# Performance work log

Measured on AMD Instinct MI355X. Metric: run time of the kernel, lower is better.

Reference implementation:

```python
import math
import jax
import jax.numpy as jnp
from jax import lax
import numpy as np

D_MODEL = 1024
BATCH = 4
SEQ = 4096
DEPTH = 4

GRID_W = 64
CTX_LEN = 256
EPS = 1e-6
N_BRANCH = 3
BRANCH_W = D_MODEL // 2
N_MOD = 9
D_FF = ((8 * D_MODEL // 3 + 255) // 256) * 256
CONV_W = 4
CONV_LEFT = 2
ML_HEADS = 4
ML_DV = BRANCH_W // ML_HEADS
ML_DK = ML_DV // 2
ML_QK = ML_HEADS * ML_DK
ML_V = BRANCH_W
ML_CHUNK = 64
LRU_WIDTH = BRANCH_W
LRU_BLOCKS = 8
LRU_BLOCK = LRU_WIDTH // LRU_BLOCKS
LRU_C = 8.0
DN_HEADS = 4
DN_DV = BRANCH_W // DN_HEADS
DN_DK = DN_DV
DN_K = DN_HEADS * DN_DK
DN_V = BRANCH_W
DN_CHUNK = 64
IN_WIDTHS = (ML_QK, ML_QK, ML_V, ML_V, 4 * ML_HEADS,
             LRU_WIDTH, LRU_WIDTH,
             DN_K, DN_K, DN_V, DN_V, 4 * DN_HEADS,
             N_BRANCH * D_MODEL)
D_IN = sum(IN_WIDTHS)


def rmsnorm(x, g):
    x32 = x.astype(jnp.float32)
    y = x32 * lax.rsqrt(jnp.mean(x32 * x32, axis=-1, keepdims=True) + EPS)
    return (y * g.astype(jnp.float32)).astype(x.dtype)


def l2norm(x):
    x32 = x.astype(jnp.float32)
    return (x32 * lax.rsqrt(jnp.sum(x32 * x32, axis=-1, keepdims=True) + EPS)).astype(x.dtype)


def modulate(x, g, shift, scale):
    return rmsnorm(x, g) * (1 + scale) + shift


def centred_conv(x, w):
    L = x.shape[1]
    xp = jnp.pad(x, ((0, 0), (CONV_LEFT, CONV_W - 1 - CONV_LEFT), (0, 0)))
    return sum(xp[:, j:j + L] * w[j] for j in range(CONV_W))


def to_chunks(a, T):
    B, L = a.shape[:2]
    return jnp.moveaxis(a.reshape((B, L // T, T) + a.shape[2:]), 1, 0)


def from_chunks(a):
    nc, B, T = a.shape[:3]
    return jnp.moveaxis(a, 0, 1).reshape((B, nc * T) + a.shape[3:])


def to_colmajor(a):
    B, S = a.shape[:2]
    rows = S // GRID_W
    a = a.reshape((B, rows, GRID_W) + a.shape[2:])
    return jnp.swapaxes(a, 1, 2).reshape((B, S) + a.shape[3:])


def from_colmajor(a):
    B, S = a.shape[:2]
    rows = S // GRID_W
    a = a.reshape((B, GRID_W, rows) + a.shape[2:])
    return jnp.swapaxes(a, 1, 2).reshape((B, S) + a.shape[3:])


def bidir_prefix(scan_fn, ctx_f, ctx_b, lat_f, lat_b, init):
    flip = lambda t: tuple(jnp.flip(a, axis=1) for a in t)
    st_f, yc_f = scan_fn(ctx_f, init)
    _, yl_f = scan_fn(lat_f, st_f)
    st_b, yc_b = scan_fn(flip(ctx_b), init)
    _, yl_b = scan_fn(flip(lat_b), st_b)
    return yc_f + jnp.flip(yc_b, axis=1), yl_f + jnp.flip(yl_b, axis=1)


def mlstm_scan(inp, state):
    dtype = inp[0].dtype
    q, k, v, ig, fg = (a.astype(jnp.float32) for a in inp)
    T = ML_CHUNK
    causal = jnp.tril(jnp.ones((T, T), dtype=bool))

    def step(carry, blk):
        C, n, m = carry
        qc, kc, vc, ic, fc = blk
        b = jnp.cumsum(jax.nn.log_sigmoid(fc), axis=1)
        logD = b[:, :, None, :] - b[:, None, :, :] + ic[:, None, :, :]
        logD = jnp.where(causal[None, :, :, None], logD, -jnp.inf)
        inter = b + m[:, None, :]
        m_t = jnp.maximum(inter, jnp.max(logD, axis=2))
        w_in = jnp.exp(inter - m_t)
        s = jnp.einsum('bthd,bshd->btsh', qc, kc) * jnp.exp(logD - m_t[:, :, None, :])
        num = jnp.einsum('btsh,bshv->bthv', s, vc) + w_in[..., None] * jnp.einsum('bthd,bhdv->bthv', qc, C)
        den = jnp.sum(s, axis=2) + w_in * jnp.einsum('bthd,bhd->bth', qc, n)
        h = num / jnp.maximum(jnp.abs(den), jnp.exp(-m_t))[..., None]
        bT = b[:, -1]
        log_ws = bT[:, None, :] - b + ic
        m_new = jnp.maximum(bT + m, jnp.max(log_ws, axis=1))
        ws = jnp.exp(log_ws - m_new[:, None, :])
        dec = jnp.exp(bT + m - m_new)
        C = dec[..., None, None] * C + jnp.einsum('bth,bthd,bthv->bhdv', ws, kc, vc)
        n = dec[..., None] * n + jnp.einsum('bth,bthd->bhd', ws, kc)
        return (C, n, m_new), h

    state, h = lax.scan(step, state, tuple(to_chunks(a, T) for a in (q, k, v, ig, fg)))
    return state, from_chunks(h).astype(dtype)


def _mlstm_prep(q, k, v, gt, gate_b):
    B, L, _ = q.shape
    q = q.reshape(B, L, ML_HEADS, ML_DK) * (ML_DK ** -0.5)
    k = k.reshape(B, L, ML_HEADS, ML_DK)
    v = v.reshape(B, L, ML_HEADS, ML_DV)
    gt = gt.reshape(B, L, 4, ML_HEADS) + gate_b
    return (q, k, v, gt[:, :, 0], gt[:, :, 2]), (q, k, v, gt[:, :, 1], gt[:, :, 3])


def _mlstm_out(h, o, norm_g):
    B, L = h.shape[:2]
    h = rmsnorm(h, norm_g.reshape(ML_HEADS, ML_DV)).reshape(B, L, ML_V)
    return h * jax.nn.sigmoid(o)


def mlstm_branch(pc, pl, gate_b, norm_g, with_ctx_out):
    fc, bc = _mlstm_prep(pc[0], pc[1], pc[2], pc[4], gate_b)
    fl, bl = _mlstm_prep(pl[0], pl[1], pl[2], pl[4], gate_b)
    B = pl[0].shape[0]
    init = (jnp.zeros((B, ML_HEADS, ML_DK, ML_DV), jnp.float32),
            jnp.zeros((B, ML_HEADS, ML_DK), jnp.float32),
            jnp.zeros((B, ML_HEADS), jnp.float32))
    hc, hl = bidir_prefix(mlstm_scan, fc, bc, fl, bl, init)
    yc = _mlstm_out(hc, pc[3], norm_g) if with_ctx_out else None
    return yc, _mlstm_out(hl, pl[3], norm_g)


def blockdiag(x, w):
    B, L, C = x.shape
    return jnp.einsum('blni,nij->blnj', x.reshape(B, L, LRU_BLOCKS, LRU_BLOCK), w).reshape(B, L, C)


def lru_scan(inp, h0):
    dtype = inp[1].dtype
    log_a, bx = (a.astype(jnp.float32) for a in inp)
    a = jnp.exp(log_a)
    bx = bx.at[:, 0].add(a[:, 0] * h0)
    comb = lambda l, r: (l[0] * r[0], r[0] * l[1] + r[1])
    _, h = lax.associative_scan(comb, (a, bx), axis=1)
    return h[:, -1], h.astype(dtype)


def _lru_prep(xb, conv_w, conv_b, w_a, b_a, w_x, b_x, lam):
    xc = centred_conv(xb, conv_w) + conv_b

    def direction(d):
        r = jax.nn.sigmoid(blockdiag(xc, w_a[d]) + b_a[d])
        i = jax.nn.sigmoid(blockdiag(xc, w_x[d]) + b_x[d])
        log_a = -LRU_C * jax.nn.softplus(-lam[d]) * r
        return (log_a, jnp.sqrt(-jnp.expm1(2 * log_a)) * (i * xc))

    return direction(0), direction(1)


def lru_branch(pc, pl, conv_w, conv_b, w_a, b_a, w_x, b_x, lam, with_ctx_out):
    fc, bc = _lru_prep(pc[0], conv_w, conv_b, w_a, b_a, w_x, b_x, lam)
    fl, bl = _lru_prep(pl[0], conv_w, conv_b, w_a, b_a, w_x, b_x, lam)
    init = jnp.zeros((pl[0].shape[0], LRU_WIDTH), jnp.float32)
    hc, hl = bidir_prefix(lru_scan, fc, bc, fl, bl, init)
    yc = hc * jax.nn.gelu(pc[1]) if with_ctx_out else None
    return yc, hl * jax.nn.gelu(pl[1])


def gdn_scan(inp, S0):
    dtype = inp[0].dtype
    q, k, v, g, beta = (a.astype(jnp.float32) for a in inp)
    T = DN_CHUNK
    incl = jnp.tril(jnp.ones((T, T), dtype=bool))
    strict = jnp.tril(jnp.ones((T, T), dtype=bool), -1)
    eye = jnp.eye(T, dtype=jnp.float32)

    def step(S, blk):
        qc, kc, vc, gc, bc = blk
        qc, kc, vc = (jnp.swapaxes(a, 1, 2) for a in (qc, kc, vc))
        gc, bc = jnp.swapaxes(gc, 1, 2), jnp.swapaxes(bc, 1, 2)
        G = jnp.cumsum(gc, axis=-1)
        diff = G[..., :, None] - G[..., None, :]
        gam = jnp.where(incl, jnp.exp(jnp.where(incl, diff, 0.0)), 0.0)
        A = jnp.where(strict, bc[..., :, None] * jnp.einsum('bhtd,bhsd->bhts', kc, kc) * gam, 0.0)
        rhs = jnp.concatenate([bc[..., None] * vc, bc[..., None] * kc * jnp.exp(G)[..., None]], axis=-1)
        sol = lax.linalg.triangular_solve(eye + A, rhs, left_side=True, lower=True, unit_diagonal=True)
        u, w = sol[..., :DN_DV], sol[..., DN_DV:]
        vnew = u - jnp.einsum('bhtk,bhkv->bhtv', w, S)
        o = (jnp.exp(G)[..., None] * jnp.einsum('bhtk,bhkv->bhtv', qc, S)
             + jnp.einsum('bhts,bhsv->bhtv', jnp.einsum('bhtk,bhsk->bhts', qc, kc) * gam, vnew))
        GT = G[..., -1]
        S = (jnp.exp(GT)[..., None, None] * S
             + jnp.einsum('bhs,bhsk,bhsv->bhkv', jnp.exp(GT[..., None] - G), kc, vnew))
        return S, jnp.swapaxes(o, 1, 2)

    S, o = lax.scan(step, S0, tuple(to_chunks(a, T) for a in (q, k, v, g, beta)))
    return S, from_chunks(o).astype(dtype)


def _gdn_prep(q, k, v, ba, conv_w, a_log, dt_bias):
    B, L, _ = q.shape
    qkv = jax.nn.silu(centred_conv(jnp.concatenate([q, k, v], axis=-1), conv_w))
    q, k, v = jnp.split(qkv, [DN_K, 2 * DN_K], axis=-1)
    q = l2norm(q.reshape(B, L, DN_HEADS, DN_DK)) * (DN_DK ** -0.5)
    k = l2norm(k.reshape(B, L, DN_HEADS, DN_DK))
    v = v.reshape(B, L, DN_HEADS, DN_DV)
    ba = ba.reshape(B, L, 4, DN_HEADS).astype(jnp.float32)
    beta = jax.nn.sigmoid(ba[:, :, 0:2])
    g = -jnp.exp(a_log.astype(jnp.float32)) * jax.nn.softplus(ba[:, :, 2:4] + dt_bias.astype(jnp.float32))
    return (q, k, v, g[:, :, 0], beta[:, :, 0]), (q, k, v, g[:, :, 1], beta[:, :, 1])


def _gdn_out(o, z, norm_g):
    B, L = o.shape[:2]
    z = z.reshape(B, L, DN_HEADS, DN_DV)
    return (rmsnorm(o, norm_g) * jax.nn.silu(z)).reshape(B, L, DN_V)


def dn_branch(pc, pl, conv_w, a_log, dt_bias, norm_g, with_ctx_out):
    fc, bc = _gdn_prep(pc[0], pc[1], pc[2], pc[4], conv_w, a_log, dt_bias)
    fl, bl = _gdn_prep(to_colmajor(pl[0]), to_colmajor(pl[1]), to_colmajor(pl[2]), to_colmajor(pl[4]),
# ... rest of the reference not shown
```

## Files before the change

### kernel.hip

```cpp
#include <hip/hip_runtime.h>
#include <hip/hip_cooperative_groups.h>
#include <cstdio>
namespace cg = cooperative_groups;

#define LAS __attribute__((address_space(3)))
#define DEVI __device__ __forceinline__
typedef unsigned short bf16_t;
typedef short bf16x8 __attribute__((ext_vector_type(8)));
typedef float f32x4 __attribute__((ext_vector_type(4)));
typedef float f32x2 __attribute__((ext_vector_type(2)));
typedef unsigned u32x4 __attribute__((ext_vector_type(4)));
typedef unsigned u32x2 __attribute__((ext_vector_type(2)));

constexpr int D = 1024, NBATCH = 4, SEQ = 4096, CTXL = 256, DEPTH = 4, DFF = 2816, DINP = 7936;
constexpr int MLAT = NBATCH * SEQ, MTOT = MLAT + NBATCH * CTXL;
constexpr int NCH = 68;
constexpr int C_MLQ = 0, C_MLK = 256, C_MLV = 512, C_MLO = 1024, C_MLG = 1536, C_LRX = 1552, C_LRY = 2064,
              C_DNQ = 2576, C_DNZ = 4112, C_DNBA = 4624, C_GATE = 4640, C_END = 7712;
constexpr float EPS = 1e-6f;

constexpr size_t SZ_WGU = (size_t)2 * DFF * D * 2, SZ_WDN = (size_t)D * DFF * 2;
constexpr size_t WS_MOD = 16384;
constexpr size_t WS_WGU = 1u << 20;
constexpr size_t WS_WDN = WS_WGU + 2 * SZ_WGU;
// ... 135 lines not shown
            PG8_LDA(At, 1, 1); PG8_STAGE(PG8_SA(1, 0), a3, voffA);
            PG8_BAR; PG8_WAIT_L(0); PG8_MMA(1, 0, At, B0); PG8_BAR; PG8_SCHED;
            PG8_STAGE(PG8_SB(1, 1), b3 + hstepB, voffB);
            PG8_WAIT_V(6); PG8_BAR; PG8_MMA(1, 1, At, B1); PG8_BAR;
        }
        E(acc, cur, wr, wc, fr, fq);
        if (!has_next) break;
#pragma unroll
        for (int a = 0; a < 2; ++a)
#pragma unroll
            for (int b = 0; b < 2; ++b)
#pragma unroll
                for (int m = 0; m < 4; ++m)
#pragma unroll
                    for (int n = 0; n < 2; ++n) acc[a][b][m][n] = (f32x4){0.f, 0.f, 0.f, 0.f};
        cur = nxt; cA = nA; cB = nB; ++ui;
    }
    PG8_WAIT_V(0);
    if (wr == 0) PG8_BAR;
    PG8_BAR;
#undef PG8_SA
#undef PG8_SB
#undef PG8_STAGE
#undef PG8_LDA
#undef PG8_LDB
#undef PG8_MMA
#undef PG8_WAIT_V
#undef PG8_WAIT_L
#undef PG8_BAR
#undef PG8_SCHED
#undef PG8_PA
#undef PG8_PB
}

struct EpiF32 {
    static constexpr bool PERM = false;
    float* C; int ldc; int row_base; size_t zstride;
    DEVI void operator()(const f32x4 (&acc)[2][2][4][2], const Unit& u, int wr, int wc, int fr, int fq) const {
        const int row0 = u.pm * BM + wr * 64 + fr - row_base, col0 = u.pn * BM + wc * 32 + 4 * fq;
#pragma unroll
        for (int ai = 0; ai < 2; ++ai)
#pragma unroll
            for (int m = 0; m < 4; ++m) { float* rowp = C + (size_t)u.z * zstride + (size_t)(row0 + ai * HALF + m * 16) * ldc + col0;
#pragma unroll
                for (int bj = 0; bj < 2; ++bj)
#pragma unroll
                    for (int n = 0; n < 2; ++n) *(f32x4*)(rowp + bj * HALF + n * 16) = acc[ai][bj][m][n]; }
    }
};
struct EpiBf16Y {
    static constexpr bool PERM = true;
    bf16_t* O; int ldc;
    DEVI void operator()(const f32x4 (&acc)[2][2][4][2], const Unit& u, int wr, int wc, int fr, int fq) const {
        const int row0 = u.pm * BM + wr * 64 + fr;
#pragma unroll
        for (int bj = 0; bj < 2; ++bj) { const int c0 = u.pn * BM + bj * HALF + wc * 32 + 8 * fq;
#pragma unroll
            for (int ai = 0; ai < 2; ++ai)
#pragma unroll
                for (int m = 0; m < 4; ++m) { float v[8];
#pragma unroll
                    for (int n = 0; n < 2; ++n)
#pragma unroll
                        for (int i = 0; i < 4; ++i) v[n * 4 + i] = acc[ai][bj][m][n][i];
                    *(u32x4*)(O + (size_t)(row0 + ai * HALF + m * 16) * ldc + c0) = pack8(v); } }
    }
};
struct EpiAtomic {
    static constexpr bool PERM = false;
    float* C; int ldc; int row_base;
    DEVI void operator()(const f32x4 (&acc)[2][2][4][2], const Unit& u, int wr, int wc, int fr, int fq) const {
        const int row0 = u.pm * BM + wr * 64 + fr - row_base, col0 = u.pn * BM + wc * 32 + 4 * fq;
#pragma unroll
        for (int ai = 0; ai < 2; ++ai)
#pragma unroll
            for (int m = 0; m < 4; ++m) { float* rowp = C + (size_t)(row0 + ai * HALF + m * 16) * ldc + col0;
#pragma unroll
                for (int bj = 0; bj < 2; ++bj)
#pragma unroll
                    for (int n = 0; n < 2; ++n)
#pragma unroll
                        for (int e = 0; e < 4; ++e) __hip_atomic_fetch_add(rowp + bj * HALF + n * 16 + e, acc[ai][bj][m][n][e], __ATOMIC_RELAXED, __HIP_MEMORY_SCOPE_AGENT); }
    }
};
struct EpiSwiGLU {
    static constexpr bool PERM = false;
    bf16_t* O; int ldc;
    DEVI void operator()(const f32x4 (&acc)[2][2][4][2], const Unit& u, int wr, int wc, int fr, int fq) const {
        const int row0 = u.pm * BM + wr * 64 + fr, col0 = u.pn * 128 + wc * 32 + 8 * fq;
#pragma unroll
        for (int ai = 0; ai < 2; ++ai)
#pragma unroll
            for (int m = 0; m < 4; ++m) {
                float v[8];
#pragma unroll
                for (int bj = 0; bj < 2; ++bj)
#pragma unroll
                    for (int i = 0; i < 4; ++i) { const float gt = acc[ai][bj][m][0][i], up = acc[ai][bj][m][1][i]; v[bj * 4 + i] = silu(gt) * up; }
                *(u32x4*)(O + (size_t)(row0 + ai * HALF + m * 16) * ldc + col0) = pack8(v);
            }
    }
};
struct EpiInProj {
    static constexpr bool PERM = true;
    bf16_t* O; int ldc;
    DEVI void operator()(const f32x4 (&acc)[2][2][4][2], const Unit& u, int wr, int wc, int fr, int fq) const {
        const int row0 = u.pm * BM + wr * 64 + fr;
#pragma unroll
        for (int bj = 0; bj < 2; ++bj) {
            const int c0 = u.pn * BM + bj * HALF + wc * 32 + 8 * fq;
            int kind = 0;
            if (c0 >= C_MLO && c0 < C_MLG) kind = 1; else if (c0 >= C_LRY && c0 < C_DNQ) kind = 2; else if (c0 >= C_DNZ && c0 < C_DNBA) kind = 3; else if (c0 >= C_GATE) kind = 1;
#define INPROJ_STORE(FN) _Pragma("unroll") for (int ai = 0; ai < 2; ++ai) _Pragma("unroll") for (int m = 0; m < 4; ++m) { float v[8]; \
                _Pragma("unroll") for (int n = 0; n < 2; ++n) _Pragma("unroll") for (int i = 0; i < 4; ++i) { const float x = acc[ai][bj][m][n][i]; v[n * 4 + i] = FN; } \
                *(u32x4*)(O + (size_t)(row0 + ai * HALF + m * 16) * ldc + c0) = pack8(v); }
            if (kind == 0) { INPROJ_STORE(x) } else if (kind == 1) { INPROJ_STORE(sigm(x)) } else if (kind == 2) { INPROJ_STORE(gelu_t(x)) } else { INPROJ_STORE(silu(x)) }
#undef INPROJ_STORE
        }
    }
};
struct EpiBranch {
    static constexpr bool PERM = false;
    const bf16_t* P; bf16_t* T; bf16_t* U;
    DEVI void operator()(const f32x4 (&acc)[2][2][4][2], const Unit& u, int wr, int wc, int fr, int fq) const {
        const int row0 = u.pm * BM + wr * 64 + fr, col0 = u.pn * BM + wc * 32 + 4 * fq; const int z = u.z;
        bf16_t* dst = z < 2 ? T : U;
#pragma unroll
        for (int ai = 0; ai < 2; ++ai)
#pragma unroll
            for (int mh = 0; mh < 2; ++mh) {
                u32x2 gr[2][2][2], tv[2][2][2];
#pragma unroll
                for (int mm = 0; mm < 2; ++mm) { const size_t row = (size_t)(row0 + ai * HALF + (mh * 2 + mm) * 16);
#pragma unroll
                    for (int bj = 0; bj < 2; ++bj)
#pragma unroll
                        for (int n = 0; n < 2; ++n) { const int col = col0 + bj * HALF + n * 16;
                            gr[mm][bj][n] = *(const u32x2*)(P + row * DINP + C_GATE + z * D + col);
                            tv[mm][bj][n] = (u32x2){0u, 0u};
                            if (z > 0) tv[mm][bj][n] = *(const u32x2*)(T + row * D + col); } }
#pragma unroll
                for (int mm = 0; mm < 2; ++mm) { const size_t row = (size_t)(row0 + ai * HALF + (mh * 2 + mm) * 16);
#pragma unroll
                    for (int bj = 0; bj < 2; ++bj)
#pragma unroll
                        for (int n = 0; n < 2; ++n) { const int col = col0 + bj * HALF + n * 16;
                            const u32x2 g2 = gr[mm][bj][n], t2 = tv[mm][bj][n]; f32x4 a = acc[ai][bj][mh * 2 + mm][n];
                            a[0] = a[0] * __uint_as_float(g2[0] << 16) + __uint_as_float(t2[0] << 16); a[1] = a[1] * __uint_as_float(g2[0] & 0xffff0000u) + __uint_as_float(t2[0] & 0xffff0000u);
                            a[2] = a[2] * __uint_as_float(g2[1] << 16) + __uint_as_float(t2[1] << 16); a[3] = a[3] * __uint_as_float(g2[1] & 0xffff0000u) + __uint_as_float(t2[1] & 0xffff0000u);
                            u32x2 w; w[0] = pk2(a[0], a[1]); w[1] = pk2(a[2], a[3]); *(u32x2*)(dst + row * D + col) = w; } }
            }
    }
};
}

DEVI int tok_row(bool gdn, int dir, int b, int c, int t) {
    if (c < 4) { int p = c * 64 + t; if (dir) p = 255 - p; return MLAT + b * 256 + p; }
    int p = (c - 4) * 64 + t; if (dir) p = 4095 - p;
    const int s = gdn ? ((p & 63) * 64 + (p >> 6)) : p;
    return b * 4096 + s;
}
DEVI int pos_row(bool gdn, int b, bool isctx, int p) {
    if (isctx) { if (p < 0 || p >= 256) return -1; return MLAT + b * 256 + p; }
    if (p < 0 || p >= 4096) return -1;
    const int s = gdn ? ((p & 63) * 64 + (p >> 6)) : p;
    return b * 4096 + s;
}
DEVI int dir_chunk(int dir, int j) { return dir ? (j < 4 ? 3 - j : 71 - j) : j; }

DEVI int gu_rowmap(int s) {
    const int n = s >= DFF ? 1 : 0, a = s - n * DFF, pn = a >> 7, r = a & 127, wc = r >> 5, fq = (r >> 3) & 3, bj = (r >> 2) & 1, i = r & 3;
    return 256 * pn + 128 * bj + 32 * wc + 16 * n + 4 * fq + i;
}
DEVI void cvt_tile(const float* src, int ldsrc, int Nvalid, int k0, int n0, bf16_t* dst, int lddst, int mode, float* buf, int lane) {
    f32x4 vv[16];
#pragma unroll
    for (int it = 0; it < 16; ++it) {
        const int row = it * 4 + (lane >> 4), c4 = (lane & 15) * 4;
        vv[it] = (f32x4){0.f, 0.f, 0.f, 0.f};
        if (n0 + c4 < Nvalid) vv[it] = *(const f32x4*)(src + (size_t)(k0 + row) * ldsrc + n0 + c4);
    }
#pragma unroll
    for (int it = 0; it < 16; ++it) {
        const int row = it * 4 + (lane >> 4), c4 = (lane & 15) * 4;
        float* bp = buf + row * 65 + c4; bp[0] = vv[it][0]; bp[1] = vv[it][1]; bp[2] = vv[it][2]; bp[3] = vv[it][3];
    }
    asm volatile("s_waitcnt lgkmcnt(0)" ::: "memory"); __builtin_amdgcn_wave_barrier();
#pragma unroll 2
    for (int it = 0; it < 8; ++it) {
        const int nc = it * 8 + (lane >> 3), kk = (lane & 7) * 8;
        float f[8];
#pragma unroll
        for (int e = 0; e < 8; ++e) f[e] = buf[(kk + e) * 65 + nc];
        const int drow = mode == 1 ? gu_rowmap(n0 + nc) : (n0 + nc);
        *(u32x4*)(dst + (size_t)drow * lddst + k0 + kk) = pack8(f);
    }
    asm volatile("s_waitcnt lgkmcnt(0)" ::: "memory"); __builtin_amdgcn_wave_barrier();
}
DEVI void convert_phase(const PW& pw0, int l, unsigned char* shm_in, int gwave, int nwaves, int wid, int lane) {
    const PW p{opq64(pw0.ws)};
    unsigned char* shm = opq(shm_in);
    float* buf = (float*)shm + wid * (64 * 65);
    unsigned char* ws = p.ws;
    for (int t = gwave; t < 6880; t += nwaves) {
        int r = t;
        if (r < 2816) { const int f = r / 1408; r -= f * 1408; const int kt = r / 88, ntl = r % 88;
            cvt_tile(pin(7) + ((size_t)(l * 2 + f)) * D * 2 * DFF, 2 * DFF, 2 * DFF, kt * 64, ntl * 64, (bf16_t*)(ws + WS_WGU + f * SZ_WGU), D, 1, buf, lane); continue; }
        r -= 2816;
        if (r < 1408) { const int f = r / 704; r -= f * 704; const int kt = r / 16, ntl = r % 16;
            cvt_tile(pin(8) + ((size_t)(l * 2 + f)) * DFF * D, D, D, kt * 64, ntl * 64, (bf16_t*)(ws + WS_WDN + f * SZ_WDN), DFF, 0, buf, lane); continue; }
        r -= 1408;
        if (r < 1984) { const int kt = r / 124, ntl = r % 124;
            cvt_tile(pin(9) + (size_t)l * D * C_END, C_END, C_END, kt * 64, ntl * 64, (bf16_t*)(ws + WS_WIN), D, 0, buf, lane); continue; }
        r -= 1984;
        if (r < 384) { const int n = r / 128; r -= n * 128; const int kt = r / 16, ntl = r % 16;
            cvt_tile(pin(23) + ((size_t)(l * 3 + n)) * 512 * D, D, D, kt * 64, ntl * 64, (bf16_t*)(ws + WS_WBR) + (size_t)n * D * 512, 512, 0, buf, lane); continue; }
        r -= 384;
        if (r < 256) { const int kt = r / 16, ntl = r % 16;
            cvt_tile(pin(24) + (size_t)l * D * D, D, D, kt * 64, ntl * 64, (bf16_t*)(ws + WS_WOUT), D, 0, buf, lane); continue; }
        r -= 256;
        { const int gate = r >> 4, dn = r & 15;
            cvt_tile(pin(gate ? 16 : 14) + ((size_t)l * 16 + dn) * 4096, 64, 64, 0, 0, (bf16_t*)(ws + WS_WLRU) + (size_t)(gate * 16 + dn) * 4096, 64, 0, buf, lane); }
    }
}

DEVI void mod_phase(const PW& pw0, unsigned char* shm_in, int wv) {
    const PW p{opq64(pw0.ws)};
    unsigned char* shm = opq(shm_in);
    float* sC = (float*)shm;
    float* red = sC + 5 * 1024;
    const int tid = MYTID;
    __syncthreads();
    for (int i = tid; i < 5 * 1024; i += 512) { const int v = i >> 10, k = i & 1023; const float x = v < 4 ? pin(1)[v * 1024 + k] : pin(3)[k]; sC[i] = silu(x); }
    __syncthreads();
    float* MOD = (float*)(p.ws + WS_MOD);
    const int cgp = tid & 15, is = tid >> 4;
    for (int task = blockIdx.x; task < DEPTH * 144; task += gridDim.x) {
        const int l = task / 144, col0 = (task % 144) * 64;
        float acc[5][4];
#pragma unroll
        for (int v = 0; v < 5; ++v)
#pragma unroll
            for (int e = 0; e < 4; ++e) acc[v][e] = 0.f;
        const float* wp = pin(4) + ((size_t)l * 1024 + is * 32) * 9216 + col0 + cgp * 4;
#pragma unroll 16
        for (int r = 0; r < 32; ++r) {
            const f32x4 w = *(const f32x4*)(wp + (size_t)r * 9216);
#pragma unroll
            for (int v = 0; v < 5; ++v) { const float s = sC[v * 1024 + is * 32 + r];
#pragma unroll
                for (int e = 0; e < 4; ++e) acc[v][e] += s * w[e]; }
        }
#pragma unroll
        for (int v = 0; v < 5; ++v)
#pragma unroll
            for (int e = 0; e < 4; ++e) red[tid * 20 + v * 4 + e] = acc[v][e];
        __syncthreads();
        if (tid < 320) { const int v = tid >> 6, c = tid & 63; float s = 0.f;
            for (int k = 0; k < 32; ++k) s += red[(k * 16 + (c >> 2)) * 20 + v * 4 + (c & 3)];
            MOD[((size_t)(l * 5 + v)) * 9216 + col0 + c] = s + pin(5)[(size_t)l * 9216 + col0 + c]; }
        __syncthreads();
    }
}

DEVI void rowwise_phase(const PW& pw0, int mode, int nrows, int l, int kgate, float coef, int gpost_i, int ln, int gpre_i, int kshift, int nzc, int gwave, int nwaves, int lane, int dry = 0) {
    const PW p{opq64(pw0.ws)};
      bf16_t* X = (bf16_t*)(p.ws + WS_X); bf16_t* Xw = dry ? (bf16_t*)(p.ws + WS_GN) : X; const float* Y0 = (const float*)(p.ws + WS_Y); const float* YC = (const float*)(p.ws + WS_GB); bf16_t* H = dry ? (bf16_t*)(p.ws + WS_GU) : (bf16_t*)(p.ws + WS_H);
    const float* MOD = (const float*)(p.ws + WS_MOD);
    const int co = lane * 4;
    u32x2 yq[4]; u32x2 xq[4];
#pragma unroll
    for (int i = 0; i < 4; ++i) { yq[i] = (u32x2){0u, 0u}; xq[i] = (u32x2){0u, 0u}; }
    if (mode != 0 && gwave < nrows && gwave < MLAT) {
#pragma unroll
        for (int i = 0; i < 4; ++i) { yq[i] = *(const u32x2*)((const bf16_t*)Y0 + (size_t)gwave * D + co + 256 * i); xq[i] = *(const u32x2*)(X + (size_t)gwave * D + co + 256 * i); }
    }
    for (int row = gwave; row < nrows; row += nwaves) {
        const int v = row < MLAT ? (row >> 12) : 4;
        f32x4 x[4], y[4];
        f32x4 pg[4], pm[4], qg[4], qa[4], qs[4];
        if (mode == 0) {
            const float* src = row < MLAT ? pin(0) + (size_t)row * D : pin(2) + (size_t)(row - MLAT) * D;
#pragma unroll
            for (int i = 0; i < 4; ++i) x[i] = *(const f32x4*)(src + co + 256 * i);
        {
            const float* gp = pin(6) + ((size_t)l * 6 + gpost_i) * D; const float* gt = MOD + ((size_t)(l * 5 + v) * 9 + kgate) * D;
            const float* gq = pin(6) + ((size_t)ln * 6 + gpre_i) * D; const float* sh = MOD + ((size_t)(ln * 5 + v) * 9 + kshift) * D; const float* sc = sh + D;
#pragma unroll
            for (int i = 0; i < 4; ++i) { pg[i] = *(const f32x4*)(gp + co + 256 * i); pm[i] = *(const f32x4*)(gt + co + 256 * i);
                qg[i] = *(const f32x4*)(gq + co + 256 * i); qa[i] = *(const f32x4*)(sh + co + 256 * i); qs[i] = *(const f32x4*)(sc + co + 256 * i); }
        }
        } else {
            if (row >= MLAT) {
                const float* Y = YC + (size_t)(row - MLAT) * D;
#pragma unroll
                for (int ih = 0; ih < 2; ++ih) {
                    f32x4 t[11][2];
#pragma unroll
                    for (int z = 0; z < 11; ++z)
#pragma unroll
                        for (int i2 = 0; i2 < 2; ++i2) t[z][i2] = z < nzc ? *(const f32x4*)(Y + (size_t)z * 1024 * D + co + 256 * (ih * 2 + i2)) : (f32x4){0.f, 0.f, 0.f, 0.f};
#pragma unroll
                    for (int i2 = 0; i2 < 2; ++i2) { f32x4 a = t[0][i2];
#pragma unroll
                        for (int z = 1; z < 11; ++z) a = a + t[z][i2];
                        y[ih * 2 + i2] = a; }
// ... 810 lines not shown
}
DEVI void lru_seq(const PW& pw0, int gtid, int nthreads) {
    const PW p{opq64(pw0.ws)};
    float* LAGG = (float*)(p.ws + WS_SM + SM_LAGG);
    for (int g = gtid; g < 4096; g += nthreads) {
        const int ch = g & 511, db = g >> 9;
        float h = 0.f;
        for (int c0 = 0; c0 < NCH; c0 += 17) {
            f32x2 v[17];
#pragma unroll
            for (int u = 0; u < 17; ++u) v[u] = *(const f32x2*)(LAGG + (((size_t)db * NCH + c0 + u) * 512 + ch) * 2);
#pragma unroll
            for (int u = 0; u < 17; ++u) { LAGG[(((size_t)db * NCH + c0 + u) * 512 + ch) * 2] = h; h = v[u][0] * h + v[u][1]; }
        }
    }
}

DEVI void gate_phase(const PW& pw0, int l, int gwave, int nwaves, int lane) {
    const PW p{opq64(pw0.ws)};
    const bf16_t* P = (const bf16_t*)(p.ws + WS_P);
    float* GT = (float*)(p.ws + WS_GATES);
    for (int w = gwave; w < 4352; w += nwaves) {
        const int kind = w >= 2176 ? 1 : 0, item = kind ? w - 2176 : w;
        const int c = item % NCH, h = (item / NCH) & 3, b = (item / (NCH * 4)) & 3, dir = item / (NCH * 16);
        float* gp = GT + (size_t)(kind * 2176 + item) * 320;
        if (kind == 0) gdn_gates(p, P, l, b, c, h, dir, gp, lane);
        else {
            const int row = tok_row(false, dir, b, c, lane);
            const float ig = bf2f(P[(size_t)row * DINP + C_MLG + dir * 4 + h]) + pin(10)[l * 16 + dir * 4 + h];
            const float fg = bf2f(P[(size_t)row * DINP + C_MLG + (2 + dir) * 4 + h]) + pin(10)[l * 16 + (2 + dir) * 4 + h];
            float bb = logsig(fg);
#pragma unroll
            for (int o = 1; o < 64; o <<= 1) { const float t = __shfl_up(bb, o, 64); if (lane >= o) bb += t; }
            const float bT = __shfl(bb, 63, 64);
            const float lw = bT - bb + ig;
            const float Mc = wmax(lw);
            float pm = ig - bb;
#pragma unroll
            for (int o = 1; o < 64; o <<= 1) { const float t = __shfl_up(pm, o, 64); if (lane >= o) pm = fmaxf(pm, t); }
            gp[lane] = bb; gp[64 + lane] = ig; gp[128 + lane] = __expf(lw - Mc); gp[192 + lane] = pm;
            if (lane == 0) { float* msc = (float*)(p.ws + WS_SM + SM_MSC) + item * 2; msc[0] = bT; msc[1] = Mc; }
        }
    }
}

#define XB_TMO      128
#define XB_XCNT(j)  (256  + 64 * (j))
#define XB_XSUB(j)  (1280 + 64 * (j))
#define XB_XGEN(j)  (2304 + 64 * (j))
#define XB_TOP      3328
#define XB_TOPGEN   3392
#define XCD_BAR_WORDS 3456
#define XB_SPIN_CAP (1u << 22)
DEVI unsigned xb_ld(unsigned* p)              { return __hip_atomic_load(p, __ATOMIC_RELAXED, __HIP_MEMORY_SCOPE_AGENT); }
DEVI unsigned xb_add(unsigned* p, unsigned v) { return __hip_atomic_fetch_add(p, v, __ATOMIC_RELAXED, __HIP_MEMORY_SCOPE_AGENT); }
DEVI unsigned xb_xcc_id() { return (unsigned)__builtin_amdgcn_s_getreg((3 << 11) | 20) & 0xFu; }
#define XB_SPIN(cond, bar) do { unsigned _sp = 0; while (cond) { __builtin_amdgcn_s_sleep(1); \
    if ((++_sp & 255u) == 0u) { if (xb_ld(&(bar)[XB_TMO])) break; if (_sp > XB_SPIN_CAP) { atomicAdd(&(bar)[XB_TMO], 1u); break; } } } } while (0)
DEVI void xcd_barrier_complete(unsigned* bar, unsigned x, unsigned G, unsigned& nloc, unsigned& nx) {
    unsigned sum, cnt, mine, sp = 0u;
    for (;;) {
        sum = 0u; cnt = 0u; mine = 0u;
#pragma unroll
        for (unsigned j = 0; j < 16; ++j) { const unsigned c = xb_ld(&bar[XB_XCNT(j)]); sum += c; cnt += (c > 0u) ? 1u : 0u; mine = (j == x) ? c : mine; }
        if (sum == G) break;
        __builtin_amdgcn_s_sleep(1);
        if ((++sp & 255u) == 0u) { if (xb_ld(&bar[XB_TMO])) break; if (sp > XB_SPIN_CAP) { atomicAdd(&bar[XB_TMO], 1u); break; } }
    }
    nloc = mine > 0u ? mine : 1u; nx = cnt > 0u ? cnt : 1u;
}
DEVI void gsync(unsigned* bar, volatile LAS unsigned* st, int G, int wv) {
    asm volatile("s_waitcnt vmcnt(0)" ::: "memory");
    __syncthreads();
    const int ln = (int)__builtin_amdgcn_mbcnt_hi(~0u, __builtin_amdgcn_mbcnt_lo(~0u, 0u));
    if (wv == 0 && ln == 0) {
        __builtin_amdgcn_s_waitcnt(0);
        const unsigned x = xb_xcc_id();
        unsigned nloc = st[0], nx = st[1];
        if (nloc == 0u) { xcd_barrier_complete(bar, x, (unsigned)G, nloc, nx); st[0] = nloc; st[1] = nx; }
        const unsigned old = xb_add(&bar[XB_XSUB(x)], 1u);
        const unsigned gen = old / nloc;
        if (old + 1u == (gen + 1u) * nloc) {
            __builtin_amdgcn_fence(__ATOMIC_RELEASE, "agent");
            asm volatile("s_waitcnt vmcnt(0)" ::: "memory");
            const unsigned og = xb_add(&bar[XB_TOP], 1u);
            const unsigned tg = og / nx;
            if (og + 1u == (tg + 1u) * nx) xb_add(&bar[XB_TOPGEN], 1u);
            else XB_SPIN(xb_ld(&bar[XB_TOPGEN]) == tg, bar);
            __builtin_amdgcn_fence(__ATOMIC_ACQUIRE, "agent");
            xb_add(&bar[XB_XGEN(x)], 1u);
            asm volatile("s_waitcnt vmcnt(0)" ::: "memory");
        } else {
            XB_SPIN(xb_ld(&bar[XB_XGEN(x)]) == gen, bar);
            __builtin_amdgcn_fence(__ATOMIC_ACQUIRE, "agent");
            asm volatile("s_waitcnt vmcnt(0)" ::: "memory");
        }
    }
    __syncthreads();
}

__global__ void __launch_bounds__(512) mega(Params p) {
    extern __shared__ __attribute__((aligned(16))) unsigned char shm[];
    cg::grid_group grid = cg::this_grid();
    const int wv = __builtin_amdgcn_readfirstlane(threadIdx.x >> 6);
    const int G = gridDim.x, nwaves = G * 8, nthreads = G * 512;
#define TIDS const int tid = MYTID, wid = tid >> 6, lane = tid & 63, gwave = blockIdx.x * 8 + wid, gtid = blockIdx.x * 512 + tid; (void)gtid; (void)gwave; (void)lane;
    LAS unsigned char* lds = (LAS unsigned char*)shm;
#define WSQ unsigned char* ws = opq64(pw.ws); bf16_t* Hb = (bf16_t*)(ws + WS_H); bf16_t* Pb = (bf16_t*)(ws + WS_P); float* Yb = (float*)(ws + WS_Y); (void)Hb; (void)Pb; (void)Yb;

    const PW pw{p.ws};
    unsigned* bar = (unsigned*)p.ws;
    volatile LAS unsigned* xst = (volatile LAS unsigned*)((LAS unsigned char*)shm + (LDS_BYTES - 16));
    if (threadIdx.x == 0) { xst[0] = 0u; xst[1] = 0u; (void)xb_add(&bar[XB_XCNT(xb_xcc_id())], 1u); }
    __syncthreads();
    for (int rep = 0; rep < REP_CVT; ++rep) {
    mod_phase(pw, shm, wv);
    { TIDS convert_phase(pw, 0, shm, gwave, nwaves, wid, lane); }
    }
    grid.sync();
    { TIDS rowwise_phase(pw, 0, MTOT, 0, 0, 0.f, 0, 0, 0, 0, 0, gwave, nwaves, lane); }
    gsync(bar, xst, G, wv);

#pragma unroll 1
    for (int l = 0; l < DEPTH; ++l) {
        const bool last = l == DEPTH - 1;
#pragma unroll 1
        for (int f = 0; f < 2; ++f) {
            if (f == 1) {
                { WSQ pg8::Gemm g{Hb, (const bf16_t*)(ws + WS_WIN), 68, 31, D, D, 1, 0, 0, 0, 0, D, 0}; pg8::Order S; S.init(68, 31, 1, G, blockIdx.x);
                  pg8::EpiInProj E{Pb, DINP}; for (int rep = 0; rep < REP_GEMM; ++rep) pg8::gemm_phase(lds, g, S, E, wv); }
                gsync(bar, xst, G, wv);
                { TIDS gate_phase(pw, l, gwave, nwaves, lane); }
                gsync(bar, xst, G, wv);
#pragma unroll 1
                for (int rep2 = 0; rep2 < REP_PREPSEQ; ++rep2) {
#pragma unroll 1
                for (int rep = 0; rep < REP_PREP; ++rep)
                {
                    gdn_prep_all(pw, l, blockIdx.x, G, shm, wv);
                    ml_prep_all(pw, l, (blockIdx.x + G / 2) % G, G, shm, wv);
                    for (int it = (blockIdx.x + G / 4) % G; it < 1088; it += G) for (int r3 = 0; r3 < REP_LRU0; ++r3) lru_item(pw, l, it, 0, shm, wv);
                }
                gsync(bar, xst, G, wv);
                for (int u = blockIdx.x; u < 256; u += G) gdn_seq_unit(pw, u, shm, wv);
                { TIDS ml_seq(pw, gtid, nthreads); }
                { TIDS lru_seq(pw, gtid, nthreads); }
                gsync(bar, xst, G, wv);
                }
                gdn_out_all(pw, l, blockIdx.x, G, last, shm, wv);
                ml_out_all(pw, l, (blockIdx.x + G / 4) % G, G, last, shm, wv);
                for (int it = (blockIdx.x + G / 2) % G; it < 1088; it += G) { if (last && ((it >> 2) % NCH) < 4) continue; if (DRY_LO) lru_item(pw, l, it, 1, shm, wv, 1); lru_item(pw, l, it, 1, shm, wv); }
                gsync(bar, xst, G, wv);
                const int nM = last ? 64 : 68;
                { WSQ pg8::Gemm g{Pb, (const bf16_t*)(ws + WS_WBR), nM, 4, 512, DINP, 3, C_MLO, C_LRY, C_DNZ, D * 512, 512, 0}; pg8::Order S; S.init(nM, 4, 3, G, blockIdx.x);
                  pg8::EpiBranch E{Pb, (bf16_t*)Yb, Hb}; for (int rep = 0; rep < REP_BR; ++rep) pg8::gemm_phase(lds, g, S, E, wv); }
                gsync(bar, xst, G, wv);
                { WSQ pg8::Gemm g{Hb, (const bf16_t*)(ws + WS_WOUT), 64, 4, D, D, 1, 0, 0, 0, 0, D, 0}; pg8::Order S; S.init(64, 4, 1, G, blockIdx.x);
                  pg8::EpiBf16Y E{(bf16_t*)Yb, D}; for (int rep = 0; rep < REP_GEMM; ++rep) pg8::gemm_phase(lds, g, S, E, wv); }
                if (!last) { WSQ pg8::Gemm g{Hb, (const bf16_t*)(ws + WS_WOUT), 4, 4, 256, D, 4, 0, 0, 0, 256, D, 256}; pg8::Order S; S.init(4, 4, 4, G, blockIdx.x, 64, 1);
                  pg8::EpiF32 E{(float*)(ws + WS_GB), D, MLAT, (size_t)1024 * D}; pg8::gemm_phase(lds, g, S, E, wv); }
                gsync(bar, xst, G, wv);
                { TIDS if (DRY_ROW) { rowwise_phase(pw, 1, nM * 256, l, 5, 1.f, 3, l, 4, 6, 4, gwave, nwaves, lane, 1); } rowwise_phase(pw, 1, nM * 256, l, 5, 1.f, 3, l, 4, 6, 4, gwave, nwaves, lane); }
                gsync(bar, xst, G, wv);
            }
            const int nM = (last && f == 1) ? 64 : 68;
            { WSQ pg8::Gemm g{Hb, (const bf16_t*)(ws + WS_WGU + f * SZ_WGU), nM, 22, D, D, 1, 0, 0, 0, 0, D, 0}; pg8::Order S; S.init(nM, 22, 1, G, blockIdx.x);
              pg8::EpiSwiGLU E{Pb, DFF}; for (int rep = 0; rep < REP_GU; ++rep) pg8::gemm_phase(lds, g, S, E, wv); }
            gsync(bar, xst, G, wv);
            { WSQ pg8::Gemm g{Pb, (const bf16_t*)(ws + WS_WDN + f * SZ_WDN), 64, 4, DFF, DFF, 1, 0, 0, 0, 0, DFF, 0}; pg8::Order S; S.init(64, 4, 1, G, blockIdx.x);
              pg8::EpiBf16Y E{(bf16_t*)Yb, D}; for (int rep = 0; rep < REP_DN; ++rep) pg8::gemm_phase(lds, g, S, E, wv); }
            if (nM == 68) { WSQ pg8::Gemm g{Pb, (const bf16_t*)(ws + WS_WDN + f * SZ_WDN), 4, 4, 256, DFF, 11, 0, 0, 0, 256, DFF, 256}; pg8::Order S; S.init(4, 4, 11, G, blockIdx.x, 64, 1);
              pg8::EpiF32 E{(float*)(ws + WS_GB), D, MLAT, (size_t)1024 * D}; for (int rep = 0; rep < REP_DNC; ++rep) pg8::gemm_phase(lds, g, S, E, wv); }
            gsync(bar, xst, G, wv);
            if (f == 0) { TIDS if (DRY_ROW) { rowwise_phase(pw, 1, nM * 256, l, 2, 0.5f, 1, l, 2, 3, 11, gwave, nwaves, lane, 1); } rowwise_phase(pw, 1, nM * 256, l, 2, 0.5f, 1, l, 2, 3, 11, gwave, nwaves, lane); }
            else if (!last) { { TIDS if (DRY_ROW) { rowwise_phase(pw, 1, nM * 256, l, 8, 0.5f, 5, l + 1, 0, 0, 11, gwave, nwaves, lane, 1); } rowwise_phase(pw, 1, nM * 256, l, 8, 0.5f, 5, l + 1, 0, 0, 11, gwave, nwaves, lane); } for (int rep = 0; rep < REP_CVT; ++rep) { TIDS convert_phase(pw, l + 1, shm, gwave, nwaves, wid, lane); } }
            else { TIDS rowwise_phase(pw, 2, MLAT, l, 8, 0.5f, 5, 0, 0, 0, 0, gwave, nwaves, lane); }
            gsync(bar, xst, G, wv);
        }
    }
}

extern "C" void kernel_launch(void* const* d_in, const int* in_sizes, int n_in, void* d_out, int out_size, void* d_ws, size_t ws_size, hipStream_t stream) {
    static int grid = 0;
    if (grid == 0) {
        if (n_in != 25 || ws_size < WS_END) { fprintf(stderr, "kernel_launch: unexpected n_in %d or ws_size %zu (need %zu)\n", n_in, ws_size, (size_t)WS_END); grid = -1; return; }
        int dev = 0, cus = 0, per_cu = 0;
        hipGetDevice(&dev); hipDeviceGetAttribute(&cus, hipDeviceAttributeMultiprocessorCount, dev);
        if (hipFuncSetAttribute((const void*)mega, hipFuncAttributeMaxDynamicSharedMemorySize, LDS_BYTES) != hipSuccess) { fprintf(stderr, "kernel_launch: hipFuncSetAttribute failed\n"); grid = -1; return; }
        if (hipOccupancyMaxActiveBlocksPerMultiprocessor(&per_cu, (const void*)mega, 512, LDS_BYTES) != hipSuccess || per_cu < 1) { fprintf(stderr, "kernel_launch: occupancy query failed (%d)\n", per_cu); per_cu = 1; }
        (void)hipGetLastError();
        grid = cus * per_cu;
    }
    if (grid < 0) return;
    if (hipMemsetAsync(d_ws, 0, 16384, stream) != hipSuccess) { fprintf(stderr, "kernel_launch: memset failed\n"); return; }
    Params p{};
    for (int i = 0; i < 25; ++i) p.in[i] = (const float*)d_in[i];
    p.out = (float*)d_out; p.ws = (unsigned char*)d_ws;
    void* args[] = {&p};
    hipError_t e = hipLaunchCooperativeKernel((const void*)mega, dim3(grid), dim3(512), args, LDS_BYTES, stream);
    if (e != hipSuccess) fprintf(stderr, "cooperative launch failed: %s (grid %d)\n", hipGetErrorString(e), grid);
}
```

Baseline: 7.944 ms.

## Split context-row branch GEMM across K with fp32 partials and reduce before out-proj

```diff
diff --git a/kernel.hip b/kernel.hip
--- a/kernel.hip
+++ b/kernel.hip
@@ -311,6 +311,34 @@
             }
     }
 };
+struct EpiBranchPart {
+    static constexpr bool PERM = false;
+    const bf16_t* P; float* PART;
+    DEVI void operator()(const f32x4 (&acc)[2][2][4][2], const Unit& u, int wr, int wc, int fr, int fq) const {
+        const int row0 = u.pm * BM + wr * 64 + fr, col0 = u.pn * BM + wc * 32 + 4 * fq; const int z = u.z;
+#pragma unroll
+        for (int ai = 0; ai < 2; ++ai)
+#pragma unroll
+            for (int mh = 0; mh < 2; ++mh) {
+                u32x2 gr[2][2][2];
+#pragma unroll
+                for (int mm = 0; mm < 2; ++mm) { const size_t row = (size_t)(row0 + ai * HALF + (mh * 2 + mm) * 16);
+#pragma unroll
+                    for (int bj = 0; bj < 2; ++bj)
+#pragma unroll
+                        for (int n = 0; n < 2; ++n) gr[mm][bj][n] = *(const u32x2*)(P + row * DINP + C_GATE + z * D + col0 + bj * HALF + n * 16); }
+#pragma unroll
+                for (int mm = 0; mm < 2; ++mm) { const size_t row = (size_t)(row0 + ai * HALF + (mh * 2 + mm) * 16);
+#pragma unroll
+                    for (int bj = 0; bj < 2; ++bj)
+#pragma unroll
+                        for (int n = 0; n < 2; ++n) { const int col = col0 + bj * HALF + n * 16;
+                            const u32x2 g2 = gr[mm][bj][n]; f32x4 a = acc[ai][bj][mh * 2 + mm][n];
+                            a[0] *= __uint_as_float(g2[0] << 16); a[1] *= __uint_as_float(g2[0] & 0xffff0000u); a[2] *= __uint_as_float(g2[1] << 16); a[3] *= __uint_as_float(g2[1] & 0xffff0000u);
+                            *(f32x4*)(PART + ((size_t)z * 1024 + (row - MLAT)) * D + col) = a; } }
+            }
+    }
+};
 }
 
 DEVI int tok_row(bool gdn, int dir, int b, int c, int t) {
@@ -1427,12 +1455,33 @@
                 for (int it = (blockIdx.x + G / 2) % G; it < 1088; it += G) { if (last && ((it >> 2) % NCH) < 4) continue; if (DRY_LO) lru_item(pw, l, it, 1, shm, wv, 1); lru_item(pw, l, it, 1, shm, wv); }
                 gsync(bar, xst, G, wv);
                 const int nM = last ? 64 : 68;
-                { WSQ pg8::Gemm g{Pb, (const bf16_t*)(ws + WS_WBR), nM, 4, 512, DINP, 3, C_MLO, C_LRY, C_DNZ, D * 512, 512, 0}; pg8::Order S; S.init(nM, 4, 3, G, blockIdx.x);
+                { WSQ pg8::Gemm g{Pb, (const bf16_t*)(ws + WS_WBR), 64, 4, 512, DINP, 3, C_MLO, C_LRY, C_DNZ, D * 512, 512, 0}; pg8::Order S; S.init(64, 4, 3, G, blockIdx.x);
                   pg8::EpiBranch E{Pb, (bf16_t*)Yb, Hb}; for (int rep = 0; rep < REP_BR; ++rep) pg8::gemm_phase(lds, g, S, E, wv); }
+                if (!last) { WSQ pg8::Gemm g{Pb, (const bf16_t*)(ws + WS_WBR), 4, 4, 512, DINP, 3, C_MLO, C_LRY, C_DNZ, D * 512, 512, 0}; pg8::Order S; S.init(4, 4, 3, G, G - 1 - blockIdx.x, 64, 1);
+                  pg8::EpiBranchPart E{Pb, (float*)(ws + WS_GB + ((size_t)32 << 20))}; pg8::gemm_phase(lds, g, S, E, wv); }
                 gsync(bar, xst, G, wv);
                 { WSQ pg8::Gemm g{Hb, (const bf16_t*)(ws + WS_WOUT), 64, 4, D, D, 1, 0, 0, 0, 0, D, 0}; pg8::Order S; S.init(64, 4, 1, G, blockIdx.x);
                   pg8::EpiBf16Y E{(bf16_t*)Yb, D}; for (int rep = 0; rep < REP_GEMM; ++rep) pg8::gemm_phase(lds, g, S, E, wv); }
                 if (!last) { WSQ pg8::Gemm g{Hb, (const bf16_t*)(ws + WS_WOUT), 4, 4, 256, D, 4, 0, 0, 0, 256, D, 256}; pg8::Order S; S.init(4, 4, 4, G, blockIdx.x, 64, 1);
+                  pg8::Unit u0;
+                  if (S.next(0, u0)) {
+                      TIDS const float* PART = (const float*)(ws + WS_GB + ((size_t)32 << 20));
+                      const int r = tid >> 1, hc = (tid & 1) * 128;
+                      const size_t off = (size_t)((u0.pm - 64) * 256 + r) * D + u0.z * 256 + hc;
+                      bf16_t* up = Hb + (size_t)(u0.pm * 256 + r) * D + u0.z * 256 + hc;
+#pragma unroll 1
+                      for (int cb = 0; cb < 128; cb += 32) {
+                          f32x4 t[3][8];
+#pragma unroll
+                          for (int zz = 0; zz < 3; ++zz)
+#pragma unroll
+                              for (int q4 = 0; q4 < 8; ++q4) t[zz][q4] = *(const f32x4*)(PART + (size_t)zz * 1024 * D + off + cb + q4 * 4);
+#pragma unroll
+                          for (int q4 = 0; q4 < 8; q4 += 2) { const f32x4 a = t[0][q4] + t[1][q4] + t[2][q4], b2 = t[0][q4 + 1] + t[1][q4 + 1] + t[2][q4 + 1];
+                              u32x4 w; w[0] = pk2(a[0], a[1]); w[1] = pk2(a[2], a[3]); w[2] = pk2(b2[0], b2[1]); w[3] = pk2(b2[2], b2[3]); *(u32x4*)(up + cb + q4 * 4) = w; }
+                      }
+                  }
+                  asm volatile("s_waitcnt vmcnt(0)" ::: "memory"); __syncthreads();
                   pg8::EpiF32 E{(float*)(ws + WS_GB), D, MLAT, (size_t)1024 * D}; pg8::gemm_phase(lds, g, S, E, wv); }
                 gsync(bar, xst, G, wv);
                 { TIDS if (DRY_ROW) { rowwise_phase(pw, 1, nM * 256, l, 5, 1.f, 3, l, 4, 6, 4, gwave, nwaves, lane, 1); } rowwise_phase(pw, 1, nM * 256, l, 5, 1.f, 3, l, 4, 6, 4, gwave, nwaves, lane); }
```

Measured after the change: 7.867 ms. Within noise of the previous version (-1.0%).
